# Performance work log

Measured on AMD Instinct MI355X. Metric: run time of the kernel, lower is better.

Reference implementation:

```python
"""One inference step of a hybrid autoregressive decoder trunk (DEPTH layers) run for a prompt group
and a sample group that share the same weights.

Per layer (post-norm, DeepNorm residual scaling, adaLN conditioning from c):
  shift1, scale1, gate1, shift2, scale2, gate2 = split(silu(c) @ w_ada + b_ada)
  u = x * (1 + scale1) + shift1                      # shared input of both token mixers
  z = u @ w_in  -> [pool | q | f | i | out_gate | gate_A | gate_B] column partition
  A: causal multi-scale pooling (windows 2,4,8,16 on four channel groups, cumulative-sum form),
     (mean - token) -> per-group linear map -> per-channel scale
  B: HGRN2 recurrence per head: f = lb + (1-lb)*sigmoid(f_in), S_t = diag(f_t) S_{t-1} + (1-f_t) i_t^T,
     o_t = S_t^T silu(q_t), per-head RMSNorm, swish output gate (chunkwise, exact per token)
  merged = sigmoid(gate_A) * (A @ w_a) + sigmoid(gate_B) * (B @ w_b);  mix = merged @ w_out
  x = LayerNorm(ALPHA * x + gate1 * mix)
  x = LayerNorm(ALPHA * x + gate2 * SwiGLU(x * (1 + scale2) + shift2))

Inputs
  x_prompt   (BATCH, SEQ, D_MODEL)            positions 0..SEQ-1
  x_sample   (DEC_BATCH, DEC_SEQ, D_MODEL)    positions PAST_LEN..PAST_LEN+DEC_SEQ-1
  state_pool (DEPTH, DEC_BATCH, POOL_BUF, D_POOL)                 last POOL_BUF pooling-input rows
  state_hgrn (DEPTH, DEC_BATCH, N_HEADS, HEAD_DIM, HEAD_DIM)      HGRN2 matrix state
  c_prompt   (BATCH, D_MODEL), c_sample (DEC_BATCH, D_MODEL)
  per-layer weights with a leading DEPTH axis
Returns the tuple
  (y_prompt        (BATCH, SEQ, D_MODEL),
   y_sample        (DEC_BATCH, DEC_SEQ, D_MODEL),
   new_pool_prompt (DEPTH, BATCH, POOL_BUF, D_POOL),
   new_hgrn_prompt (DEPTH, BATCH, N_HEADS, HEAD_DIM, HEAD_DIM),
   new_pool_sample (DEPTH, DEC_BATCH, POOL_BUF, D_POOL),
   new_hgrn_sample (DEPTH, DEC_BATCH, N_HEADS, HEAD_DIM, HEAD_DIM))
"""
import jax, jax.numpy as jnp
from jax import lax

D_MODEL = 1024
BATCH = 8
SEQ = 2048
DEPTH = 1
DEC_BATCH = 128
DEC_SEQ = 8
PAST_LEN = 16384

POOL_WINDOWS = (2, 4, 8, 16)
N_POOL_GROUPS = len(POOL_WINDOWS)
POOL_GROUP = D_MODEL // 8
D_POOL = N_POOL_GROUPS * POOL_GROUP
POOL_BUF = max(POOL_WINDOWS) - 1
HEAD_DIM = 128
D_HGRN = D_MODEL
N_HEADS = D_HGRN // HEAD_DIM
CHUNK = 64
D_FF = ((8 * D_MODEL // 3 + 255) // 256) * 256
D_IN = D_POOL + 4 * D_HGRN + 2 * D_MODEL
ALPHA = (2.0 * DEPTH) ** 0.25
BETA = (8.0 * DEPTH) ** -0.25
LN_EPS = 1e-5
RMS_EPS = 1e-6


def layer_norm(x, g, b):
    xf = x.astype(jnp.float32)
    mu = jnp.mean(xf, axis=-1, keepdims=True)
    var = jnp.mean(jnp.square(xf - mu), axis=-1, keepdims=True)
    return ((xf - mu) * lax.rsqrt(var + LN_EPS) * g + b).astype(x.dtype)


def pool_mixer(u, buf, start, w_pool_grp, pool_scale):
    """u: (B, L, D_POOL); buf: (B, POOL_BUF, D_POOL) rows preceding u. Trailing-window means
    (count = number of valid positions) minus the token, per-group linear map, per-channel scale."""
    L = u.shape[1]
    ext = jnp.concatenate([buf.astype(u.dtype), u], axis=1).astype(jnp.float32)
    cs = jnp.concatenate([jnp.zeros_like(ext[:, :1]), jnp.cumsum(ext, axis=1)], axis=1)
    end = cs[:, POOL_BUF + 1:]
    pos = start + jnp.arange(L)
    uf = u.astype(jnp.float32)
    outs = []
    for gi, w in enumerate(POOL_WINDOWS):
        sl = slice(gi * POOL_GROUP, (gi + 1) * POOL_GROUP)
        begin = cs[:, POOL_BUF + 1 - w: POOL_BUF + 1 - w + L, sl]
        cnt = jnp.minimum(pos + 1, w).astype(jnp.float32)[None, :, None]
        mean = (end[..., sl] - begin) / cnt
        outs.append(jnp.einsum('blc,cd->bld', mean - uf[..., sl], w_pool_grp[gi]))
    y = jnp.concatenate(outs, axis=-1) * pool_scale
    return y.astype(u.dtype), ext[:, -POOL_BUF:].astype(u.dtype)


def chunked_gated_recurrence(q, k, v, logf, s0):
    """Exact per-token recurrence S_t = diag(exp(logf_t)) S_{t-1} + k_t v_t^T, o_t = S_t^T q_t,
    evaluated chunkwise. q, k, logf: (B, L, H, K); v: (B, L, H, V); s0: (B, H, K, V)."""
    B, L, H, K = q.shape
    V = v.shape[-1]
    C = CHUNK if L % CHUNK == 0 else L
    N = L // C
    rs = lambda t: t.reshape(B, N, C, H, t.shape[-1])
    q, k, v, logf = rs(q), rs(k), rs(v), rs(logf)
    b = jnp.cumsum(logf, axis=2)
    qd = q * jnp.exp(b)
    kd = k * jnp.exp(-b)
    kt = k * jnp.exp(b[:, :, -1:] - b)
    causal = jnp.tril(jnp.ones((C, C), dtype=bool))
    att = jnp.where(causal, jnp.einsum('bnthk,bnshk->bnhts', qd, kd), 0.0)
    o_intra = jnp.einsum('bnhts,bnshv->bnthv', att, v)
    chunk_decay = jnp.moveaxis(jnp.exp(b[:, :, -1]), 1, 0)
    chunk_kv = jnp.moveaxis(jnp.einsum('bnshk,bnshv->bnhkv', kt, v), 1, 0)

    def step(s, inp):
        dec, kv = inp
        return dec[..., None] * s + kv, s

    s_final, s_starts = lax.scan(step, s0, (chunk_decay, chunk_kv))
    o_inter = jnp.einsum('bnthk,nbhkv->bnthv', qd, s_starts)
    return (o_intra + o_inter).reshape(B, L, H, V), s_final


def hgrn2_mixer(z_q, z_f, z_i, z_og, s0, lb, hgrn_norm_w):
    B, L, _ = z_q.shape
    f32 = jnp.float32
    heads = lambda t: t.reshape(B, L, N_HEADS, HEAD_DIM)
    q = heads(jax.nn.silu(z_q.astype(f32)))
    f = lb + (1.0 - lb) * jax.nn.sigmoid(z_f.astype(f32))
    k = heads(1.0 - f)
    logf = heads(jnp.log(f))
    v = heads(z_i.astype(f32))
    o, s_new = chunked_gated_recurrence(q, k, v, logf, s0.astype(f32))
    o = o * lax.rsqrt(jnp.mean(jnp.square(o), axis=-1, keepdims=True) + RMS_EPS)
    o = o.reshape(B, L, D_HGRN) * hgrn_norm_w * jax.nn.silu(z_og.astype(f32))
    return o.astype(z_q.dtype), s_new.astype(s0.dtype)


def trunk_layer(x, c, pool_buf, hgrn_s, start, lb,
                w_ada, b_ada, w_in, w_pool_grp, pool_scale, hgrn_norm_w,
                w_a, w_b, w_out, ln1_g, ln1_b, w_gate, w_up, w_down, ln2_g, ln2_b):
    mod = jax.nn.silu(c) @ w_ada + b_ada
    sh1, sc1, g1, sh2, sc2, g2 = jnp.split(mod[:, None, :], 6, axis=-1)
    u = x * (1 + sc1) + sh1
    z = u @ w_in
    z_pool, z_q, z_f, z_i, z_og, z_ga, z_gb = jnp.split(
        z, [D_POOL, D_POOL + D_HGRN, D_POOL + 2 * D_HGRN, D_POOL + 3 * D_HGRN,
            D_POOL + 4 * D_HGRN, D_POOL + 4 * D_HGRN + D_MODEL], axis=-1)
    y_pool, new_buf = pool_mixer(z_pool, pool_buf, start, w_pool_grp, pool_scale)
    y_hgrn, new_s = hgrn2_mixer(z_q, z_f, z_i, z_og, hgrn_s, lb, hgrn_norm_w)
    merged = jax.nn.sigmoid(z_ga) * (y_pool @ w_a) + jax.nn.sigmoid(z_gb) * (y_hgrn @ w_b)
    x = layer_norm(ALPHA * x + g1 * (merged @ w_out), ln1_g, ln1_b)
    h = x * (1 + sc2) + sh2
    ffn = (jax.nn.silu(h @ w_gate) * (h @ w_up)) @ w_down
    x = layer_norm(ALPHA * x + g2 * ffn, ln2_g, ln2_b)
    return x, new_buf, new_s


def setup_inputs(seed: int = 0) -> dict:
    key = jax.random.key(seed)
    ks = jax.random.split(key, 24)
    nrm = lambda k, shape, s: jax.random.normal(k, shape, jnp.float32) * s
    Dl = DEPTH
    return {
        "x_prompt": nrm(ks[0], (BATCH, SEQ, D_MODEL), 1.0),
        "x_sample": nrm(ks[1], (DEC_BATCH, DEC_SEQ, D_MODEL), 1.0),
        "state_pool": nrm(ks[2], (Dl, DEC_BATCH, POOL_BUF, D_POOL), 1.0),
        "state_hgrn": nrm(ks[3], (Dl, DEC_BATCH, N_HEADS, HEAD_DIM, HEAD_DIM), 0.5),
        "c_prompt": nrm(ks[4], (BATCH, D_MODEL), 1.0),
        "c_sample": nrm(ks[5], (DEC_BATCH, D_MODEL), 1.0),
        "w_ada": nrm(ks[6], (Dl, D_MODEL, 6 * D_MODEL), 0.5 * D_MODEL ** -0.5),
        "b_ada": nrm(ks[7], (Dl, 6 * D_MODEL), 0.01),
        "w_in": nrm(ks[8], (Dl, D_MODEL, D_IN), D_MODEL ** -0.5),
        "w_pool_grp": nrm(ks[9], (Dl, N_POOL_GROUPS, POOL_GROUP, POOL_GROUP), POOL_GROUP ** -0.5),
        "pool_scale": 1.0 + nrm(ks[10], (Dl, D_POOL), 0.1),
        "lb_logits": nrm(ks[11], (Dl + 1, D_HGRN), 0.1),
        "hgrn_norm_w": 1.0 + nrm(ks[12], (Dl, D_HGRN), 0.1),
        "w_a": nrm(ks[13], (Dl, D_POOL, D_MODEL), BETA * D_POOL ** -0.5),
        "w_b": nrm(ks[14], (Dl, D_HGRN, D_MODEL), BETA * D_HGRN ** -0.5),
        "w_out": nrm(ks[15], (Dl, D_MODEL, D_MODEL), BETA * D_MODEL ** -0.5),
        "ln1_g": 1.0 + nrm(ks[16], (Dl, D_MODEL), 0.1),
        "ln1_b": nrm(ks[17], (Dl, D_MODEL), 0.01),
        "w_gate": nrm(ks[18], (Dl, D_MODEL, D_FF), D_MODEL ** -0.5),
        "w_up": nrm(ks[19], (Dl, D_MODEL, D_FF), D_MODEL ** -0.5),
        "w_down": nrm(ks[20], (Dl, D_FF, D_MODEL), BETA * D_FF ** -0.5),
        "ln2_g": 1.0 + nrm(ks[21], (Dl, D_MODEL), 0.1),
        "ln2_b": nrm(ks[22], (Dl, D_MODEL), 0.01),
    }


def reference(x_prompt, x_sample, state_pool, state_hgrn, c_prompt, c_sample,
              w_ada, b_ada, w_in, w_pool_grp, pool_scale, lb_logits, hgrn_norm_w,
              w_a, w_b, w_out, ln1_g, ln1_b, w_gate, w_up, w_down, ln2_g, ln2_b):
    lb_all = jnp.cumsum(jax.nn.softmax(lb_logits.astype(jnp.float32), axis=0), axis=0)
    xp, xs = x_prompt, x_sample
    pool_p, hgrn_p, pool_s, hgrn_s = [], [], [], []
    for l in range(DEPTH):
        params = (w_ada[l], b_ada[l], w_in[l], w_pool_grp[l], pool_scale[l], hgrn_norm_w[l],
                  w_a[l], w_b[l], w_out[l], ln1_g[l], ln1_b[l], w_gate[l], w_up[l], w_down[l],
                  ln2_g[l], ln2_b[l])
        buf0 = jnp.zeros((xp.shape[0], POOL_BUF, D_POOL), xp.dtype)
        s0 = jnp.zeros((xp.shape[0], N_HEADS, HEAD_DIM, HEAD_DIM), state_hgrn.dtype)
        xp, bp, sp = trunk_layer(xp, c_prompt, buf0, s0, 0, lb_all[l], *params)
        xs, bs, ss = trunk_layer(xs, c_sample, state_pool[l], state_hgrn[l], PAST_LEN, lb_all[l], *params)
        pool_p.append(bp)
        hgrn_p.append(sp)
        pool_s.append(bs)
        hgrn_s.append(ss)
    return (xp, xs, jnp.stack(pool_p), jnp.stack(hgrn_p), jnp.stack(pool_s), jnp.stack(hgrn_s))
```

## Files before the change

kernel.hip:

```cpp
#include <hip/hip_runtime.h>
#include <hip/hip_cooperative_groups.h>
#include <cstdio>
namespace cg = cooperative_groups;

#ifndef N_LAUNCH_MODE
#define N_LAUNCH_MODE 0
#endif

constexpr int DM = 1024, NTOK = 17408, NPTOK = 16384, SEQ = 2048, NBP = 8, NBS = 128, DSEQ = 8;
constexpr int DIN = 6656, DFF = 2816, DPOOL = 512, NH = 8, HD = 128, PBUF = 15, NMODC = 6144;
constexpr float ALPHA = 1.1892071150027210f;
constexpr float LN_EPS = 1e-5f, RMS_EPS = 1e-6f;
constexpr int NSEG = 4, SEGLEN = SEQ / NSEG, CH = 64, NCHSEG = SEGLEN / CH;
constexpr size_t O_YP = 0, O_YS = 16777216, O_PP = 17825792, O_HP = 17887232, O_PS = 18935808, O_HS = 19918848;
constexpr size_t S35 = 35651584;
constexpr size_t WS_WIN = 0, WS_WADA = 13631488, WS_WEFF = 26214400, WS_WB = 27262976, WS_WOUT = 29360128, WS_WGU = 31457280,
                 WS_WDN = 42991616, WS_CACT = 48758784, WS_MOD = 49283072, WS_QS = 55574528, WS_ZF = WS_QS + S35, WS_OG = WS_ZF + S35,
                 WS_VV = WS_OG + S35, WS_GB = WS_VV + S35, WS_DMB = WS_GB + S35, WS_NEED = WS_VV + 98041856;
constexpr size_t WS_SLOC = 0, WS_SDEC = 16777216;
constexpr int LDS_BYTES = 131072 + 16;
constexpr size_t WS_BAR = 260571136;
#define DIAG 0
#if DIAG
#define DG(x) (x)
// ... 110 lines not shown
            for (int b = 0; b < 2; ++b)
#pragma unroll
                for (int m = 0; m < 4; ++m)
#pragma unroll
                    for (int n = 0; n < 2; ++n) acc[a][b][m][n] = (f32x4){0.f, 0.f, 0.f, 0.f};
        cur = nxt; cA = nA; cB = nB; ++ui;
    }
    PG8_WAIT_V(0);
    if (wr == 0) PG8_BAR;
    PG8_BAR;
    if constexpr (Epi::AFTER_DRAIN) { E.fused(acc, cur, wr, wc, fr, fq, lds, wid, lane); S.done(cur); }
#undef PG8_SA
#undef PG8_SB
#undef PG8_STAGE
#undef PG8_LDA
#undef PG8_LDB
#undef PG8_MMA
#undef PG8_WAIT_V
#undef PG8_WAIT_L
#undef PG8_BAR
#undef PG8_SCHED
}
}

using pg8::bf16_t; using pg8::bf16x8; using pg8::f32x4; using pg8::u32x4; using pg8::u32x2; using pg8::cvt_pk_bf16;
#define LAS __attribute__((address_space(3)))

__device__ __forceinline__ float sigm(float x) { return __builtin_amdgcn_rcpf(1.f + __expf(-x)); }
__device__ __forceinline__ float silu_(float x) { return x * sigm(x); }
__device__ __forceinline__ float bf2f(unsigned b) { return __uint_as_float(b << 16); }
__device__ __forceinline__ bf16_t f2bf(float f) { unsigned u = __float_as_uint(f); u += 0x7FFFu + ((u >> 16) & 1u); return (bf16_t)(u >> 16); }
__device__ __forceinline__ int mrow_of(int tok) { return tok < NPTOK ? (tok >> 11) : 8 + ((tok - NPTOK) >> 3); }
__device__ __forceinline__ u32x4 pack8(const f32x4 a, const f32x4 b) { u32x4 r; r[0] = cvt_pk_bf16(a[0], a[1]); r[1] = cvt_pk_bf16(a[2], a[3]); r[2] = cvt_pk_bf16(b[0], b[1]); r[3] = cvt_pk_bf16(b[2], b[3]); return r; }
__device__ __forceinline__ void unpack8(const u32x4 r, f32x4& a, f32x4& b) {
    a[0] = bf2f(r[0] & 0xffffu); a[1] = __uint_as_float(r[0] & 0xffff0000u); a[2] = bf2f(r[1] & 0xffffu); a[3] = __uint_as_float(r[1] & 0xffff0000u);
    b[0] = bf2f(r[2] & 0xffffu); b[1] = __uint_as_float(r[2] & 0xffff0000u); b[2] = bf2f(r[3] & 0xffffu); b[3] = __uint_as_float(r[3] & 0xffff0000u); }

#define EPI_LOOP_ROWS _Pragma("unroll") for (int ai = 0; ai < 2; ++ai) _Pragma("unroll") for (int m = 0; m < 4; ++m)
struct EpiAda {
    static constexpr bool PERM = false, AFTER_DRAIN = false;
    float* C; const float* bias;
    __device__ __forceinline__ void operator()(const f32x4 (&acc)[2][2][4][2], const pg8::Unit& u, int wr, int wc, int fr, int fq) const {
        const int row0 = u.pm * 256 + wr * 64 + fr, col0 = u.pn * 256 + wc * 32 + 4 * fq;
        EPI_LOOP_ROWS { float* rowp = C + (size_t)(row0 + ai * 128 + m * 16) * NMODC + col0;
#pragma unroll
            for (int bj = 0; bj < 2; ++bj)
#pragma unroll
                for (int n = 0; n < 2; ++n) *(f32x4*)(rowp + bj * 128 + n * 16) = acc[ai][bj][m][n] + *(const f32x4*)(bias + col0 + bj * 128 + n * 16); }
    }
};
struct EpiZ {
    static constexpr bool PERM = true, AFTER_DRAIN = false;
    float* zp; bf16_t *qs, *zf, *vv, *og, *ga, *gb; const float* nw;
    __device__ __forceinline__ void operator()(const f32x4 (&acc)[2][2][4][2], const pg8::Unit& u, int wr, int wc, int fr, int fq) const {
        const int row0 = u.pm * 256 + wr * 64 + fr;
        if (u.pn < 2) {
            const int col0 = u.pn * 256 + wc * 32 + 8 * fq;
            EPI_LOOP_ROWS { float* rowp = zp + (size_t)(row0 + ai * 128 + m * 16) * DPOOL + col0;
#pragma unroll
                for (int bj = 0; bj < 2; ++bj) { *(f32x4*)(rowp + bj * 128) = acc[ai][bj][m][0]; *(f32x4*)(rowp + bj * 128 + 4) = acc[ai][bj][m][1]; } }
            return;
        }
        const int seg = (u.pn - 2) >> 2, col0 = ((u.pn - 2) & 3) * 256 + wc * 32 + 8 * fq;
        bf16_t* dst = seg == 0 ? qs : seg == 1 ? zf : seg == 2 ? vv : seg == 3 ? og : seg == 4 ? ga : gb;
        f32x4 w0[2], w1[2];
#pragma unroll
        for (int bj = 0; bj < 2; ++bj) { w0[bj] = (f32x4){1.f, 1.f, 1.f, 1.f}; w1[bj] = w0[bj]; if (seg == 3) { w0[bj] = *(const f32x4*)(nw + col0 + bj * 128); w1[bj] = *(const f32x4*)(nw + col0 + bj * 128 + 4); } }
        EPI_LOOP_ROWS { bf16_t* rowp = dst + (size_t)(row0 + ai * 128 + m * 16) * DM + col0;
#pragma unroll
            for (int bj = 0; bj < 2; ++bj) { f32x4 v0 = acc[ai][bj][m][0], v1 = acc[ai][bj][m][1];
                if (seg == 0 || seg == 3) {
#pragma unroll
                    for (int i = 0; i < 4; ++i) { v0[i] = silu_(v0[i]) * w0[bj][i]; v1[i] = silu_(v1[i]) * w1[bj][i]; }
                } else if (seg >= 4) {
#pragma unroll
                    for (int i = 0; i < 4; ++i) { v0[i] = sigm(v0[i]); v1[i] = sigm(v1[i]); }
                }
                *(u32x4*)(rowp + bj * 128) = pack8(v0, v1); } }
    }
};
struct EpiP {
    static constexpr bool PERM = true, AFTER_DRAIN = false;
    float* tmp; const bf16_t* ga;
    __device__ __forceinline__ void operator()(const f32x4 (&acc)[2][2][4][2], const pg8::Unit& u, int wr, int wc, int fr, int fq) const {
        const int row0 = u.pm * 256 + wr * 64 + fr, col0 = u.pn * 256 + wc * 32 + 8 * fq;
        EPI_LOOP_ROWS { const size_t ro = (size_t)(row0 + ai * 128 + m * 16) * DM + col0;
#pragma unroll
            for (int bj = 0; bj < 2; ++bj) { f32x4 g0, g1; unpack8(*(const u32x4*)(ga + ro + bj * 128), g0, g1);
                *(f32x4*)(tmp + ro + bj * 128) = acc[ai][bj][m][0] * g0; *(f32x4*)(tmp + ro + bj * 128 + 4) = acc[ai][bj][m][1] * g1; } }
    }
};
struct EpiM {
    static constexpr bool PERM = true, AFTER_DRAIN = false;
    const float* tmp; const bf16_t* gb; bf16_t* mrg;
    __device__ __forceinline__ void operator()(const f32x4 (&acc)[2][2][4][2], const pg8::Unit& u, int wr, int wc, int fr, int fq) const {
        const int row0 = u.pm * 256 + wr * 64 + fr, col0 = u.pn * 256 + wc * 32 + 8 * fq;
        EPI_LOOP_ROWS { const size_t ro = (size_t)(row0 + ai * 128 + m * 16) * DM + col0;
#pragma unroll
            for (int bj = 0; bj < 2; ++bj) { f32x4 g0, g1; unpack8(*(const u32x4*)(gb + ro + bj * 128), g0, g1);
                const f32x4 t0 = *(const f32x4*)(tmp + ro + bj * 128), t1 = *(const f32x4*)(tmp + ro + bj * 128 + 4);
                *(u32x4*)(mrg + ro + bj * 128) = pack8(t0 + acc[ai][bj][m][0] * g0, t1 + acc[ai][bj][m][1] * g1); } }
    }
};
struct EpiRes {
    static constexpr bool PERM = false, AFTER_DRAIN = false;
    const float* resp; const float* ress; const float* mod; int goff; float* r;
    __device__ __forceinline__ void operator()(const f32x4 (&acc)[2][2][4][2], const pg8::Unit& u, int wr, int wc, int fr, int fq) const {
        const int row0 = u.pm * 256 + wr * 64 + fr, col0 = u.pn * 256 + wc * 32 + 4 * fq;
        EPI_LOOP_ROWS { const int row = row0 + ai * 128 + m * 16; const float* xr = row < NPTOK ? resp + (size_t)row * DM : ress + (size_t)(row - NPTOK) * DM;
            const float* gr = mod + (size_t)mrow_of(row) * NMODC + goff + col0; float* rr = r + (size_t)row * DM + col0;
#pragma unroll
            for (int bj = 0; bj < 2; ++bj)
#pragma unroll
                for (int n = 0; n < 2; ++n) { const int o = bj * 128 + n * 16; *(f32x4*)(rr + o) = *(const f32x4*)(xr + col0 + o) * ALPHA + *(const f32x4*)(gr + o) * acc[ai][bj][m][n]; } }
    }
};
struct EpiGU {
    static constexpr bool PERM = true, AFTER_DRAIN = false;
    bf16_t* act;
    __device__ __forceinline__ void operator()(const f32x4 (&acc)[2][2][4][2], const pg8::Unit& u, int wr, int wc, int fr, int fq) const {
        const int row0 = u.pm * 256 + wr * 64 + fr, col0 = (u.pn * 256 + wc * 32 + 8 * fq) >> 1;
        EPI_LOOP_ROWS { bf16_t* rowp = act + (size_t)(row0 + ai * 128 + m * 16) * DFF + col0;
#pragma unroll
            for (int bj = 0; bj < 2; ++bj) { const f32x4 g = acc[ai][bj][m][0], up = acc[ai][bj][m][1]; u32x2 o;
                o[0] = cvt_pk_bf16(silu_(g[0]) * up[0], silu_(g[1]) * up[1]); o[1] = cvt_pk_bf16(silu_(g[2]) * up[2], silu_(g[3]) * up[3]);
                *(u32x2*)(rowp + bj * 64) = o; } }
    }
};
__device__ void transpose_job(const float* __restrict__ src, int K, int N, bf16_t* __restrict__ dst, int mode, LAS float* tile, int& job, int G) {
    const int tid = threadIdx.x, ntn = N / 256, ntiles = (K / 64) * ntn;
    for (int t = 0; t < ntiles; ++t, ++job) {
        if ((job % G) != (int)blockIdx.x) continue;
        const int k0 = (t / ntn) * 64, n0 = (t % ntn) * 256;
        { const int r = tid >> 4, c4 = tid & 15; f32x4 v[2][4];
#pragma unroll
          for (int rr = 0; rr < 2; ++rr)
#pragma unroll
              for (int q = 0; q < 4; ++q) v[rr][q] = *(const f32x4*)(src + (size_t)(k0 + r + rr * 32) * N + n0 + q * 64 + c4 * 4);
#pragma unroll
          for (int rr = 0; rr < 2; ++rr)
#pragma unroll
              for (int q = 0; q < 4; ++q)
#pragma unroll
                  for (int i = 0; i < 4; ++i) tile[(r + rr * 32) * 257 + q * 64 + c4 * 4 + i] = v[rr][q][i]; }
        __syncthreads();
        { const int k8 = tid & 7;
#pragma unroll
          for (int q = 0; q < 4; ++q) { const int nr = (tid >> 3) + 64 * q; float v[8];
#pragma unroll
              for (int i = 0; i < 8; ++i) v[i] = tile[(k8 * 8 + i) * 257 + nr];
              const int n = n0 + nr; const int nd = mode == 0 ? n : ((n >> 2) * 8 + (n & 3) + (mode == 2 ? 4 : 0));
              u32x4 o; o[0] = cvt_pk_bf16(v[0], v[1]); o[1] = cvt_pk_bf16(v[2], v[3]); o[2] = cvt_pk_bf16(v[4], v[5]); o[3] = cvt_pk_bf16(v[6], v[7]);
              *(u32x4*)(dst + (size_t)nd * K + k0 + k8 * 8) = o; } }
        __syncthreads();
    }
}
__device__ void phase_prep(const Params& p, LAS unsigned char* lds) {
    const int G = gridDim.x, tid = threadIdx.x; unsigned char* ws = p.ws;
    LAS float* tile = (LAS float*)lds;
    int job = 0;
    transpose_job(p.in[6], DM, NMODC, (bf16_t*)(ws + WS_WADA), 0, tile, job, G);
    transpose_job(p.in[8], DM, DIN, (bf16_t*)(ws + WS_WIN), 0, tile, job, G);
    transpose_job(p.in[14], DM, DM, (bf16_t*)(ws + WS_WB), 0, tile, job, G);
    transpose_job(p.in[15], DM, DM, (bf16_t*)(ws + WS_WOUT), 0, tile, job, G);
    transpose_job(p.in[18], DM, DFF, (bf16_t*)(ws + WS_WGU), 1, tile, job, G);
    transpose_job(p.in[19], DM, DFF, (bf16_t*)(ws + WS_WGU), 2, tile, job, G);
    transpose_job(p.in[20], DFF, DM, (bf16_t*)(ws + WS_WDN), 0, tile, job, G);
    { const float* wg = p.in[9]; const float* ps = p.in[10]; const float* wa = p.in[13]; bf16_t* weff = (bf16_t*)(ws + WS_WEFF);
      for (int it = 0; it < 256; ++it, ++job) {
          if ((job % G) != (int)blockIdx.x) continue;
          const int g = it >> 6, cb = (it >> 1) & 31, nb = it & 1, n = nb * 512 + tid;
          float a[4] = {0.f, 0.f, 0.f, 0.f};
          const float* wap = wa + (size_t)(g * 128) * DM + n; const float* wgp = wg + (size_t)(g * 128 + cb * 4) * 128; const float* psp = ps + g * 128;
#pragma unroll 16
          for (int d = 0; d < 128; ++d) { const float w = wap[(size_t)d * DM] * psp[d];
#pragma unroll
              for (int i = 0; i < 4; ++i) a[i] += wgp[i * 128 + d] * w; }
          u32x2 o; o[0] = cvt_pk_bf16(a[0], a[1]); o[1] = cvt_pk_bf16(a[2], a[3]);
          *(u32x2*)(weff + (size_t)n * DPOOL + g * 128 + cb * 4) = o; } }
    { bf16_t* ca = (bf16_t*)(ws + WS_CACT);
      for (int i = blockIdx.x * 512 + tid; i < 256 * DM / 8; i += G * 512) { const int row = i >> 7, c8 = (i & 127) * 8; u32x4 o = {0u, 0u, 0u, 0u};
          if (row < 136) { const float* s = row < 8 ? p.in[4] + (size_t)row * DM + c8 : p.in[5] + (size_t)(row - 8) * DM + c8; const f32x4 a = *(const f32x4*)s, b = *(const f32x4*)(s + 4);
              o[0] = cvt_pk_bf16(silu_(a[0]), silu_(a[1])); o[1] = cvt_pk_bf16(silu_(a[2]), silu_(a[3])); o[2] = cvt_pk_bf16(silu_(b[0]), silu_(b[1])); o[3] = cvt_pk_bf16(silu_(b[2]), silu_(b[3])); }
          *(u32x4*)(ca + (size_t)row * DM + c8) = o; } }
}
__device__ void phase_u(const Params& p) {
    const float* mod = (const float*)(p.ws + WS_MOD); bf16_t* u = (bf16_t*)(p.out + O_HS);
    for (int i = blockIdx.x * 512 + threadIdx.x; i < NTOK * DM / 8; i += gridDim.x * 512) { const int tok = i >> 7, c8 = (i & 127) * 8;
        const float* xr = tok < NPTOK ? p.in[0] + (size_t)tok * DM + c8 : p.in[1] + (size_t)(tok - NPTOK) * DM + c8; const float* mr = mod + (size_t)mrow_of(tok) * NMODC + c8;
// ... 138 lines not shown
                if (fr == 0) *(LAS float*)(lds + L_RED + ((wid & 1) * 64 + ti * 16 + fq * 4 + j) * 4) = q; }
        }
        { float d[4];
#pragma unroll
          for (int j = 0; j < 4; ++j) d[j] = *(const LAS float*)(lds + L_DEC + (crow + j) * 4);
#pragma unroll
          for (int n = 0; n < 8; ++n) {
#pragma unroll
              for (int j = 0; j < 4; ++j) S[n][j] *= d[j];
#pragma unroll
              for (int k = 0; k < 2; ++k) S[n] = MFMA16(LDSV(L_KT + ((wid * 16 + fr) * TS_ + k * 32 + fq * 8) * 2), LDSV(L_VT + ((n * 16 + fr) * TS_ + k * 32 + fq * 8) * 2), S[n]);
              if (n & 1) __builtin_amdgcn_sched_barrier(0); } }
        __syncthreads();
        if (PASSB) {
#pragma unroll
            for (int n = 0; n < 8; ++n) { u32x2 w; w[0] = cvt_pk_bf16(S[n][0], S[n][1]); w[1] = cvt_pk_bf16(S[n][2], S[n][3]); *(LAS u32x2*)(lds + L_ST + ((n * 16 + fr) * QS_ + crow) * 2) = w; }
#pragma unroll
            for (int j = 0; j < 4; ++j) { const int t = ti * 16 + fq * 4 + j;
                const float ri = rsqrtf((*(const LAS float*)(lds + L_RED + t * 4) + *(const LAS float*)(lds + L_RED + (64 + t) * 4)) * (1.f / HD) + RMS_EPS);
#pragma unroll
                for (int n = 0; n < 4; ++n) *(LAS bf16_t*)(lds + L_VT + (t * 128 + ((wid & 1) * 4 + n) * 16 + fr) * 2) = f2bf(o[n][j] * ri); }
            __syncthreads();
#pragma unroll
            for (int i = 0; i < 2; ++i) { const u32x4 yv = *(const LAS u32x4*)(lds + L_VT + ((ptok + 32 * i) * 128 + pch) * 2); f32x4 y0, y1, g0, g1; unpack8(yv, y0, y1); unpack8(cg_[i], g0, g1);
                *(u32x4*)(yh + (size_t)(tok0 + ptok + 32 * i) * DM + h * HD + pch) = pack8(y0 * g0, y1 * g1); }
        }
    }
    if (PASSB) {
        if (seg == NSEG - 1) { float* dst = p.out + O_HP + (size_t)(b * NH + h) * HD * HD + crow * HD + fr;
#pragma unroll
            for (int n = 0; n < 8; ++n)
#pragma unroll
                for (int j = 0; j < 4; ++j) dst[j * HD + n * 16] = S[n][j] * DG(1.00837f); }
    } else {
        float* sl = sloc + (size_t)((b * NH + h) * NSEG + seg) * HD * HD + crow * HD + fr;
#pragma unroll
        for (int n = 0; n < 8; ++n)
#pragma unroll
            for (int j = 0; j < 4; ++j) sl[j * HD + n * 16] = S[n][j];
        if (tg == 0) sdec[((b * NH + h) * NSEG + seg) * HD + c] = segtot;
    }
}
constexpr int L2_Q = 0, L2_K = 4096, L2_F = 8192, L2_V = 12288, L2_OG = 16384, L2_PO = 20480, L2_RED = 36864;
__device__ void hgrn_sample_item(const Params& p, LAS unsigned char* lds, int bs, int h) {
    const int tid = threadIdx.x, v = tid & 127, cq = tid >> 7, lane = tid & 63, wid = tid >> 6;
    const bf16_t* qs = (const bf16_t*)(p.ws + WS_QS); const bf16_t* zf = (const bf16_t*)(p.ws + WS_ZF); const bf16_t* vv = (const bf16_t*)(p.ws + WS_VV); const bf16_t* og = (const bf16_t*)(p.ws + WS_OG);
    bf16_t* yh = (bf16_t*)p.out;
    const float* s0 = p.in[3] + (size_t)(bs * NH + h) * HD * HD; float* s1 = p.out + O_HS + (size_t)(bs * NH + h) * HD * HD;
    float S[32];
#pragma unroll
    for (int i = 0; i < 32; ++i) S[i] = s0[(cq * 32 + i) * HD + v];
    __syncthreads();
    { const float l0 = p.in[11][h * HD + v], l1 = p.in[11][DM + h * HD + v]; const float lbv = sigm(l0 - l1), oml = 1.f - lbv;
#pragma unroll
      for (int r = 0; r < 2; ++r) { const int t = cq * 2 + r; const size_t gi = (size_t)(NPTOK + bs * DSEQ + t) * DM + h * HD + v; const float sg = sigm(bf2f(zf[gi]));
          *(LAS float*)(lds + L2_Q + (t * 128 + v) * 4) = bf2f(qs[gi]); *(LAS float*)(lds + L2_K + (t * 128 + v) * 4) = oml * (1.f - sg); *(LAS float*)(lds + L2_F + (t * 128 + v) * 4) = lbv + oml * sg;
          *(LAS float*)(lds + L2_V + (t * 128 + v) * 4) = bf2f(vv[gi]); *(LAS float*)(lds + L2_OG + (t * 128 + v) * 4) = bf2f(og[gi]); } }
    __syncthreads();
#pragma unroll 1
    for (int t = 0; t < DSEQ; ++t) { const float vt = *(const LAS float*)(lds + L2_V + (t * 128 + v) * 4); float po = 0.f;
#pragma unroll
        for (int i4 = 0; i4 < 8; ++i4) { const int co = (t * 128 + cq * 32 + i4 * 4) * 4;
            const f32x4 f = *(const LAS f32x4*)(lds + L2_F + co), k = *(const LAS f32x4*)(lds + L2_K + co), q = *(const LAS f32x4*)(lds + L2_Q + co);
#pragma unroll
            for (int i = 0; i < 4; ++i) { S[i4 * 4 + i] = f[i] * S[i4 * 4 + i] + k[i] * vt; po += S[i4 * 4 + i] * q[i]; } }
        *(LAS float*)(lds + L2_PO + ((t * 4 + cq) * 128 + v) * 4) = po; }
#pragma unroll
    for (int i = 0; i < 32; ++i) s1[(cq * 32 + i) * HD + v] = S[i] * DG(1.01265f);
    __syncthreads();
    float ov[2];
#pragma unroll
    for (int r = 0; r < 2; ++r) { const int t = cq * 2 + r; float o = 0.f;
#pragma unroll
        for (int g = 0; g < 4; ++g) o += *(const LAS float*)(lds + L2_PO + ((t * 4 + g) * 128 + v) * 4);
        ov[r] = o; float q = o * o;
#pragma unroll
        for (int s = 32; s; s >>= 1) q += __shfl_xor(q, s);
        if (lane == 0) *(LAS float*)(lds + L2_RED + (t * 2 + (wid & 1)) * 4) = q; }
    __syncthreads();
#pragma unroll
    for (int r = 0; r < 2; ++r) { const int t = cq * 2 + r; const float ri = rsqrtf((*(const LAS float*)(lds + L2_RED + (t * 2) * 4) + *(const LAS float*)(lds + L2_RED + (t * 2 + 1) * 4)) * (1.f / HD) + RMS_EPS);
        yh[(size_t)(NPTOK + bs * DSEQ + t) * DM + h * HD + v] = f2bf(ov[r] * ri * *(const LAS float*)(lds + L2_OG + (t * 128 + v) * 4)); }
}
#define XB_TMO      128
#define XB_XCNT(j)  (256  + 64 * (j))
#define XB_XSUB(j)  (1280 + 64 * (j))
#define XB_XGEN(j)  (2304 + 64 * (j))
#define XB_TOP      3328
#define XB_TOPGEN   3392
#define XCD_BAR_WORDS 3456
#define XB_SPIN_CAP (1u << 18)

__device__ __forceinline__ unsigned xb_ld(unsigned* p)              { return __hip_atomic_load(p, __ATOMIC_RELAXED, __HIP_MEMORY_SCOPE_AGENT); }
__device__ __forceinline__ unsigned xb_add(unsigned* p, unsigned v) { return __hip_atomic_fetch_add(p, v, __ATOMIC_RELAXED, __HIP_MEMORY_SCOPE_AGENT); }
__device__ __forceinline__ unsigned xb_xcc_id() { return (unsigned)__builtin_amdgcn_s_getreg((3 << 11) | 20) & 0xFu; }
#define XB_SPIN(cond, bar) do { unsigned _sp = 0; while (cond) { __builtin_amdgcn_s_sleep(1); \
    if ((++_sp & 255u) == 0u) { if (xb_ld(&(bar)[XB_TMO])) break; if (_sp > XB_SPIN_CAP) { atomicAdd(&(bar)[XB_TMO], 1u); break; } } } } while (0)

struct XcdBarrier {
    unsigned* bar; unsigned x;
    volatile LAS unsigned* st;
};

__device__ __forceinline__ XcdBarrier xcd_barrier_post(unsigned* bar, volatile LAS unsigned* st) {
    XcdBarrier b; b.bar = bar; b.x = xb_xcc_id(); b.st = st;
    if (threadIdx.x == 0) (void)xb_add(&bar[XB_XCNT(b.x)], 1u);
    return b;
}
__device__ __forceinline__ void xcd_barrier_complete(unsigned* bar, unsigned x, unsigned& nloc, unsigned& nx) {
    const unsigned G = gridDim.x * gridDim.y * gridDim.z;
    unsigned sum, cnt, mine, sp = 0u;
    for (;;) {
        sum = 0u; cnt = 0u; mine = 0u;
#pragma unroll
        for (unsigned j = 0; j < 16; ++j) { const unsigned c = xb_ld(&bar[XB_XCNT(j)]); sum += c; cnt += (c > 0u) ? 1u : 0u; mine = (j == x) ? c : mine; }
        if (sum == G) break;
        __builtin_amdgcn_s_sleep(1);
        if ((++sp & 255u) == 0u) { if (xb_ld(&bar[XB_TMO])) break; if (sp > XB_SPIN_CAP) { atomicAdd(&bar[XB_TMO], 1u); break; } }
    }
    nloc = mine > 0u ? mine : 1u; nx = cnt > 0u ? cnt : 1u;
}

__device__ __forceinline__ void xcd_barrier(const XcdBarrier& b) {
    asm volatile("s_waitcnt vmcnt(0)" ::: "memory");
    __syncthreads();
    if (threadIdx.x == 0) {
        unsigned* bar = b.bar;
        __builtin_amdgcn_s_waitcnt(0);
        unsigned nloc = b.st[0], nx = b.st[1];
        if (nloc == 0u) { xcd_barrier_complete(bar, b.x, nloc, nx); b.st[0] = nloc; b.st[1] = nx; }
        const unsigned old = xb_add(&bar[XB_XSUB(b.x)], 1u);
        const unsigned gen = old / nloc;
        if (old + 1u == (gen + 1u) * nloc) {
            __builtin_amdgcn_fence(__ATOMIC_RELEASE, "agent");
            asm volatile("s_waitcnt vmcnt(0)" ::: "memory");
            const unsigned og = xb_add(&bar[XB_TOP], 1u);
            const unsigned tg = og / nx;
            if (og + 1u == (tg + 1u) * nx) xb_add(&bar[XB_TOPGEN], 1u);
            else XB_SPIN(xb_ld(&bar[XB_TOPGEN]) == tg, bar);
            __builtin_amdgcn_fence(__ATOMIC_ACQUIRE, "agent");
            xb_add(&bar[XB_XGEN(b.x)], 1u);
            asm volatile("s_waitcnt vmcnt(0)" ::: "memory");
        } else {
            XB_SPIN(xb_ld(&bar[XB_XGEN(b.x)]) == gen, bar);
            __builtin_amdgcn_fence(__ATOMIC_ACQUIRE, "agent");
            asm volatile("s_waitcnt vmcnt(0)" ::: "memory");
        }
    }

    __syncthreads();
}
constexpr int N_PHASES = 12;
template <int PH> __device__ __forceinline__ void run_phase(const Params& p, LAS unsigned char* lds) {
    unsigned char* ws = p.ws; const int G = gridDim.x, bid = blockIdx.x;
    float* mod = (float*)(ws + WS_MOD);
    if constexpr (PH == 0) phase_prep(p, lds);
    else if constexpr (PH == 1) { pg8::Gemm g{(const bf16_t*)(ws + WS_CACT), (const bf16_t*)(ws + WS_WADA), 256, NMODC, DM}; pg8::StaticOrder S; S.init(256, NMODC, G, bid);
        EpiAda E{mod, p.in[7]}; pg8::gemm_phase(lds, g, S, E); }
    else if constexpr (PH == 2) phase_u(p);
    else if constexpr (PH == 3) { pg8::Gemm g{(const bf16_t*)(p.out + O_HS), (const bf16_t*)(ws + WS_WIN), NTOK, DIN, DM}; pg8::StaticOrder S; S.init(NTOK, DIN, G, bid);
        EpiZ E{p.out, (bf16_t*)(ws + WS_QS), (bf16_t*)(ws + WS_ZF), (bf16_t*)(ws + WS_VV), (bf16_t*)(ws + WS_OG), (bf16_t*)((unsigned char*)p.out + S35), (bf16_t*)(ws + WS_GB), p.in[12]};
        pg8::gemm_phase(lds, g, S, E); }
    else if constexpr (PH == 4) { phase_pool(p);
        for (int it = bid; it < NBP * NH * (NSEG - 1); it += G) hgrn_item<false>(p, lds, it / (NH * (NSEG - 1)), (it / (NSEG - 1)) % NH, it % (NSEG - 1)); }
    else if constexpr (PH == 5) {
        for (int it = bid; it < NBP * NH * NSEG + NBS * NH; it += G) {
            if (it < NBP * NH * NSEG) hgrn_item<true>(p, lds, it / (NH * NSEG), (it / NSEG) % NH, it % NSEG);
            else { const int s = it - NBP * NH * NSEG; hgrn_sample_item(p, lds, s >> 3, s & 7); } } }
    else if constexpr (PH == 6) { pg8::StaticOrder S; S.init(NTOK, DM, G, bid);
#if !defined(P6) || P6 == 0
        { pg8::Gemm g{(const bf16_t*)(ws + WS_DMB), (const bf16_t*)(ws + WS_WEFF), NTOK, DM, DPOOL}; EpiP E{(float*)(ws + WS_QS), (const bf16_t*)((unsigned char*)p.out + S35)}; pg8::gemm_phase(lds, g, S, E); }
#endif
#if !defined(P6) || P6 == 1
        { pg8::Gemm g{(const bf16_t*)p.out, (const bf16_t*)(ws + WS_WB), NTOK, DM, DM}; EpiM E{(const float*)(ws + WS_QS), (const bf16_t*)(ws + WS_GB), (bf16_t*)(ws + WS_VV)}; pg8::gemm_phase(lds, g, S, E); }
#endif
    }
    else if constexpr (PH == 7) { pg8::Gemm g{(const bf16_t*)(ws + WS_VV), (const bf16_t*)(ws + WS_WOUT), NTOK, DM, DM}; pg8::StaticOrder S; S.init(NTOK, DM, G, bid);
        EpiRes E{p.in[0], p.in[1], mod, 2 * DM, p.out}; pg8::gemm_phase(lds, g, S, E); }
    else if constexpr (PH == 8) phase_ln<true>(p);
    else if constexpr (PH == 9) { pg8::Gemm g{(const bf16_t*)(ws + WS_OG), (const bf16_t*)(ws + WS_WGU), NTOK, 2 * DFF, DM}; pg8::StaticOrder S; S.init(NTOK, 2 * DFF, G, bid);
        EpiGU E{(bf16_t*)(ws + WS_VV)}; pg8::gemm_phase(lds, g, S, E); }
    else if constexpr (PH == 10) { pg8::Gemm g{(const bf16_t*)(ws + WS_VV), (const bf16_t*)(ws + WS_WDN), NTOK, DM, DFF}; pg8::StaticOrder S; S.init(NTOK, DM, G, bid);
        const float* x1 = (const float*)(ws + WS_QS); EpiRes E{x1, x1 + (size_t)NPTOK * DM, mod, 5 * DM, p.out}; pg8::gemm_phase(lds, g, S, E); }
    else phase_ln<false>(p);
}
#if N_LAUNCH_MODE == 0
#define RUN_PHASE(PH) { const __attribute__((address_space(4))) Params* q_ = kp; asm volatile("" : "+s"(q_)); const Params lp_ = *(const Params*)q_; run_phase<PH>(lp_, lds); }
#define PHASE_SYNC(PH) RUN_PHASE(PH) xcd_barrier(xb);
__global__ __launch_bounds__(512, 2) void mega(Params p) {
    extern __shared__ __attribute__((aligned(16))) unsigned char shm[];
    LAS unsigned char* lds = (LAS unsigned char*)shm;
#if defined(__HIP_DEVICE_COMPILE__)
    cg::grid_group grid = cg::this_grid();
    const __attribute__((address_space(4))) Params* kp = (const __attribute__((address_space(4))) Params*)__builtin_amdgcn_kernarg_segment_ptr();
    LAS unsigned* stw = (LAS unsigned*)(lds + 131072);
    if (threadIdx.x == 0) { stw[0] = 0u; stw[1] = 0u; stw[2] = 0u; stw[3] = 0u; }
    __syncthreads();
    const XcdBarrier xb = xcd_barrier_post((unsigned*)(p.ws + WS_BAR), (volatile LAS unsigned*)stw);
    RUN_PHASE(0) grid.sync();
    PHASE_SYNC(1) PHASE_SYNC(2) PHASE_SYNC(3) PHASE_SYNC(4) PHASE_SYNC(5) PHASE_SYNC(6) PHASE_SYNC(7) PHASE_SYNC(8) PHASE_SYNC(9) PHASE_SYNC(10)
    RUN_PHASE(11)
#endif
}
#else
template <int PH> __global__ __launch_bounds__(512, 2) void mega(Params p) {
    extern __shared__ __attribute__((aligned(16))) unsigned char shm[];
    run_phase<PH>(p, (LAS unsigned char*)shm);
}
template <int PH> static void launch_phase(const Params& p, int grid, hipStream_t stream) {
    static bool attr = false;
    if (!attr) { (void)hipFuncSetAttribute((const void*)mega<PH>, hipFuncAttributeMaxDynamicSharedMemorySize, LDS_BYTES); attr = true; }
    hipLaunchKernelGGL(mega<PH>, dim3(grid), dim3(512), LDS_BYTES, stream, p);
}
#endif

extern "C" void kernel_launch(void* const* d_in, const int* in_sizes, int n_in, void* d_out, int out_size, void* d_ws, size_t ws_size, hipStream_t stream) {
    static int grid_blocks = 0;
    if (!grid_blocks) {
        int dev = 0, cus = 0, per_cu = 0;
        (void)hipGetDevice(&dev); (void)hipDeviceGetAttribute(&cus, hipDeviceAttributeMultiprocessorCount, dev);
#if N_LAUNCH_MODE == 0
        if (hipFuncSetAttribute((const void*)mega, hipFuncAttributeMaxDynamicSharedMemorySize, LDS_BYTES) != hipSuccess) fprintf(stderr, "hipFuncSetAttribute failed\n");
        if (hipOccupancyMaxActiveBlocksPerMultiprocessor(&per_cu, (const void*)mega, 512, LDS_BYTES) != hipSuccess || per_cu < 1) { fprintf(stderr, "occupancy query: %d\n", per_cu); per_cu = 1; }
        (void)hipGetLastError();
#else
        per_cu = 1;
#endif
        grid_blocks = cus * per_cu;
        if (ws_size < WS_BAR + 16384 || n_in != 23) fprintf(stderr, "kernel_launch: ws_size %zu < %zu or n_in %d != 23\n", ws_size, (size_t)WS_NEED, n_in);
    }
    Params p{};
    for (int i = 0; i < 23; ++i) p.in[i] = (const float*)d_in[i];
    p.out = (float*)d_out; p.ws = (unsigned char*)d_ws;
#if N_LAUNCH_MODE == 0
    (void)hipMemsetAsync((unsigned char*)d_ws + WS_BAR, 0, XCD_BAR_WORDS * sizeof(unsigned), stream);
    void* args[] = {&p};
    hipError_t e = hipLaunchCooperativeKernel((const void*)mega, dim3(grid_blocks), dim3(512), args, LDS_BYTES, stream);
    if (e != hipSuccess) fprintf(stderr, "cooperative launch failed: %s (grid %d)\n", hipGetErrorString(e), grid_blocks);
#else
    launch_phase<0>(p, grid_blocks, stream); launch_phase<1>(p, grid_blocks, stream); launch_phase<2>(p, grid_blocks, stream); launch_phase<3>(p, grid_blocks, stream);
    launch_phase<4>(p, grid_blocks, stream); launch_phase<5>(p, grid_blocks, stream); launch_phase<6>(p, grid_blocks, stream); launch_phase<7>(p, grid_blocks, stream);
    launch_phase<8>(p, grid_blocks, stream); launch_phase<9>(p, grid_blocks, stream); launch_phase<10>(p, grid_blocks, stream); launch_phase<11>(p, grid_blocks, stream);
#endif
}
```

Baseline: 1.337 ms.

## Split N=1024 GEMM phases into 256-row tiles plus small 64x64 tail GEMMs

The N=1024 GEMMs in phases 6, 7 and 10 now cover only the 16384 prompt rows with the big 256x256 tiled path. The remaining 1024 sample rows are handled by a new 64x64 small_gemm with a double-buffered LDS pipeline, followed by per-fragment epilogue helpers. The aim is to even out the tile count across workgroups, since 17408 rows give a ragged 68 row-tiles by 4 column-tiles against the grid size. The trade-off is an extra serial pass of 256 small tiles after the main GEMM, which may leave many workgroups idle, plus new epilogue code paths to keep correct.

```diff
diff --git a/kernel.hip b/kernel.hip
--- a/kernel.hip
+++ b/kernel.hip
@@ -216,6 +216,8 @@
 struct EpiP {
     static constexpr bool PERM = true, AFTER_DRAIN = false;
     float* tmp; const bf16_t* ga;
+    __device__ __forceinline__ void small4(int row, int col, const f32x4 v) const { const size_t ro = (size_t)row * DM + col; const u32x2 g = *(const u32x2*)(ga + ro);
+        f32x4 gf; gf[0] = bf2f(g[0] & 0xffffu); gf[1] = __uint_as_float(g[0] & 0xffff0000u); gf[2] = bf2f(g[1] & 0xffffu); gf[3] = __uint_as_float(g[1] & 0xffff0000u); *(f32x4*)(tmp + ro) = v * gf; }
     __device__ __forceinline__ void operator()(const f32x4 (&acc)[2][2][4][2], const pg8::Unit& u, int wr, int wc, int fr, int fq) const {
         const int row0 = u.pm * 256 + wr * 64 + fr, col0 = u.pn * 256 + wc * 32 + 8 * fq;
         EPI_LOOP_ROWS { const size_t ro = (size_t)(row0 + ai * 128 + m * 16) * DM + col0;
@@ -227,6 +229,9 @@
 struct EpiM {
     static constexpr bool PERM = true, AFTER_DRAIN = false;
     const float* tmp; const bf16_t* gb; bf16_t* mrg;
+    __device__ __forceinline__ void small4(int row, int col, const f32x4 v) const { const size_t ro = (size_t)row * DM + col; const u32x2 g = *(const u32x2*)(gb + ro);
+        f32x4 gf; gf[0] = bf2f(g[0] & 0xffffu); gf[1] = __uint_as_float(g[0] & 0xffff0000u); gf[2] = bf2f(g[1] & 0xffffu); gf[3] = __uint_as_float(g[1] & 0xffff0000u);
+        const f32x4 t = *(const f32x4*)(tmp + ro) + v * gf; u32x2 o; o[0] = cvt_pk_bf16(t[0], t[1]); o[1] = cvt_pk_bf16(t[2], t[3]); *(u32x2*)(mrg + ro) = o; }
     __device__ __forceinline__ void operator()(const f32x4 (&acc)[2][2][4][2], const pg8::Unit& u, int wr, int wc, int fr, int fq) const {
         const int row0 = u.pm * 256 + wr * 64 + fr, col0 = u.pn * 256 + wc * 32 + 8 * fq;
         EPI_LOOP_ROWS { const size_t ro = (size_t)(row0 + ai * 128 + m * 16) * DM + col0;
@@ -239,6 +244,8 @@
 struct EpiRes {
     static constexpr bool PERM = false, AFTER_DRAIN = false;
     const float* resp; const float* ress; const float* mod; int goff; float* r;
+    __device__ __forceinline__ void small4(int row, int col, const f32x4 v) const { const float* xr = row < NPTOK ? resp + (size_t)row * DM : ress + (size_t)(row - NPTOK) * DM;
+        *(f32x4*)(r + (size_t)row * DM + col) = *(const f32x4*)(xr + col) * ALPHA + *(const f32x4*)(mod + (size_t)mrow_of(row) * NMODC + goff + col) * v; }
     __device__ __forceinline__ void operator()(const f32x4 (&acc)[2][2][4][2], const pg8::Unit& u, int wr, int wc, int fr, int fq) const {
         const int row0 = u.pm * 256 + wr * 64 + fr, col0 = u.pn * 256 + wc * 32 + 4 * fq;
         EPI_LOOP_ROWS { const int row = row0 + ai * 128 + m * 16; const float* xr = row < NPTOK ? resp + (size_t)row * DM : ress + (size_t)(row - NPTOK) * DM;
@@ -543,6 +550,39 @@
     for (int r = 0; r < 2; ++r) { const int t = cq * 2 + r; const float ri = rsqrtf((*(const LAS float*)(lds + L2_RED + (t * 2) * 4) + *(const LAS float*)(lds + L2_RED + (t * 2 + 1) * 4)) * (1.f / HD) + RMS_EPS);
         yh[(size_t)(NPTOK + bs * DSEQ + t) * DM + h * HD + v] = f2bf(ov[r] * ri * *(const LAS float*)(lds + L2_OG + (t * 128 + v) * 4)); }
 }
+template <class Epi> __device__ void small_gemm(LAS unsigned char* lds, const bf16_t* __restrict__ A, const bf16_t* __restrict__ Bt, int K, int tm, int tn, const Epi& E) {
+    const int tid = threadIdx.x, wid = tid >> 6, lane = tid & 63, fr = lane & 15, fq = lane >> 4;
+    const int row0 = NPTOK + tm * 64, col0 = tn * 64;
+    const bf16_t* Ab = A + (size_t)row0 * K + (size_t)(tid >> 5) * K + (tid & 31) * 8; const bf16_t* Bb = Bt + (size_t)col0 * K + (size_t)(tid >> 5) * K + (tid & 31) * 8;
+    const int loff = (tid >> 5) * 512 + (((tid & 31) ^ ((tid >> 5) & 15)) << 4);
+    u32x4 ra[4], rb[4];
+    f32x4 acc[2]; acc[0] = (f32x4){0.f, 0.f, 0.f, 0.f}; acc[1] = acc[0];
+    const int nk = K >> 8;
+#pragma unroll
+    for (int i = 0; i < 4; ++i) { ra[i] = *(const u32x4*)(Ab + (size_t)(16 * i) * K); rb[i] = *(const u32x4*)(Bb + (size_t)(16 * i) * K); }
+    __syncthreads();
+#pragma unroll
+    for (int i = 0; i < 4; ++i) { *(LAS u32x4*)(lds + loff + i * 8192) = ra[i]; *(LAS u32x4*)(lds + 32768 + loff + i * 8192) = rb[i]; }
+    __syncthreads();
+    const int arow = (wid & 3) * 16 + fr, brow = (wid >> 2) * 32 + fr;
+    for (int t = 0; t < nk; ++t) {
+        const int buf = (t & 1) * 65536;
+        if (t + 1 < nk) {
+#pragma unroll
+            for (int i = 0; i < 4; ++i) { ra[i] = *(const u32x4*)(Ab + (size_t)(16 * i) * K + (t + 1) * 256); rb[i] = *(const u32x4*)(Bb + (size_t)(16 * i) * K + (t + 1) * 256); } }
+#pragma unroll
+        for (int kk = 0; kk < 8; ++kk) { const int sw = ((kk * 4 + fq) ^ fr) << 4;
+            const bf16x8 a = *(const LAS bf16x8*)(lds + buf + arow * 512 + sw);
+#pragma unroll
+            for (int s2 = 0; s2 < 2; ++s2) { const bf16x8 bb = *(const LAS bf16x8*)(lds + buf + 32768 + (brow + s2 * 16) * 512 + sw); acc[s2] = __builtin_amdgcn_mfma_f32_16x16x32_bf16(bb, a, acc[s2], 0, 0, 0); } }
+        if (t + 1 < nk) {
+#pragma unroll
+            for (int i = 0; i < 4; ++i) { *(LAS u32x4*)(lds + (buf ^ 65536) + loff + i * 8192) = ra[i]; *(LAS u32x4*)(lds + (buf ^ 65536) + 32768 + loff + i * 8192) = rb[i]; } }
+        __syncthreads();
+    }
+#pragma unroll
+    for (int s2 = 0; s2 < 2; ++s2) E.small4(row0 + arow, col0 + (wid >> 2) * 32 + s2 * 16 + fq * 4, acc[s2]);
+}
 #define XB_TMO      128
 #define XB_XCNT(j)  (256  + 64 * (j))
 #define XB_XSUB(j)  (1280 + 64 * (j))
@@ -628,21 +668,21 @@
         for (int it = bid; it < NBP * NH * NSEG + NBS * NH; it += G) {
             if (it < NBP * NH * NSEG) hgrn_item<true>(p, lds, it / (NH * NSEG), (it / NSEG) % NH, it % NSEG);
             else { const int s = it - NBP * NH * NSEG; hgrn_sample_item(p, lds, s >> 3, s & 7); } } }
-    else if constexpr (PH == 6) { pg8::StaticOrder S; S.init(NTOK, DM, G, bid);
-#if !defined(P6) || P6 == 0
-        { pg8::Gemm g{(const bf16_t*)(ws + WS_DMB), (const bf16_t*)(ws + WS_WEFF), NTOK, DM, DPOOL}; EpiP E{(float*)(ws + WS_QS), (const bf16_t*)((unsigned char*)p.out + S35)}; pg8::gemm_phase(lds, g, S, E); }
-#endif
-#if !defined(P6) || P6 == 1
-        { pg8::Gemm g{(const bf16_t*)p.out, (const bf16_t*)(ws + WS_WB), NTOK, DM, DM}; EpiM E{(const float*)(ws + WS_QS), (const bf16_t*)(ws + WS_GB), (bf16_t*)(ws + WS_VV)}; pg8::gemm_phase(lds, g, S, E); }
-#endif
-    }
-    else if constexpr (PH == 7) { pg8::Gemm g{(const bf16_t*)(ws + WS_VV), (const bf16_t*)(ws + WS_WOUT), NTOK, DM, DM}; pg8::StaticOrder S; S.init(NTOK, DM, G, bid);
-        EpiRes E{p.in[0], p.in[1], mod, 2 * DM, p.out}; pg8::gemm_phase(lds, g, S, E); }
+    else if constexpr (PH == 6) { pg8::StaticOrder S; S.init(NPTOK, DM, G, bid);
+        const EpiP EP{(float*)(ws + WS_QS), (const bf16_t*)((unsigned char*)p.out + S35)}; const EpiM EM{(const float*)(ws + WS_QS), (const bf16_t*)(ws + WS_GB), (bf16_t*)(ws + WS_VV)};
+        { pg8::Gemm g{(const bf16_t*)(ws + WS_DMB), (const bf16_t*)(ws + WS_WEFF), NPTOK, DM, DPOOL}; pg8::gemm_phase(lds, g, S, EP); }
+        { pg8::Gemm g{(const bf16_t*)p.out, (const bf16_t*)(ws + WS_WB), NPTOK, DM, DM}; pg8::gemm_phase(lds, g, S, EM); }
+        for (int it = bid; it < 256; it += G) { small_gemm(lds, (const bf16_t*)(ws + WS_DMB), (const bf16_t*)(ws + WS_WEFF), DPOOL, it >> 4, it & 15, EP);
+            small_gemm(lds, (const bf16_t*)p.out, (const bf16_t*)(ws + WS_WB), DM, it >> 4, it & 15, EM); } }
+    else if constexpr (PH == 7) { pg8::Gemm g{(const bf16_t*)(ws + WS_VV), (const bf16_t*)(ws + WS_WOUT), NPTOK, DM, DM}; pg8::StaticOrder S; S.init(NPTOK, DM, G, bid);
+        const EpiRes E{p.in[0], p.in[1], mod, 2 * DM, p.out}; pg8::gemm_phase(lds, g, S, E);
+        for (int it = bid; it < 256; it += G) small_gemm(lds, (const bf16_t*)(ws + WS_VV), (const bf16_t*)(ws + WS_WOUT), DM, it >> 4, it & 15, E); }
     else if constexpr (PH == 8) phase_ln<true>(p);
     else if constexpr (PH == 9) { pg8::Gemm g{(const bf16_t*)(ws + WS_OG), (const bf16_t*)(ws + WS_WGU), NTOK, 2 * DFF, DM}; pg8::StaticOrder S; S.init(NTOK, 2 * DFF, G, bid);
         EpiGU E{(bf16_t*)(ws + WS_VV)}; pg8::gemm_phase(lds, g, S, E); }
-    else if constexpr (PH == 10) { pg8::Gemm g{(const bf16_t*)(ws + WS_VV), (const bf16_t*)(ws + WS_WDN), NTOK, DM, DFF}; pg8::StaticOrder S; S.init(NTOK, DM, G, bid);
-        const float* x1 = (const float*)(ws + WS_QS); EpiRes E{x1, x1 + (size_t)NPTOK * DM, mod, 5 * DM, p.out}; pg8::gemm_phase(lds, g, S, E); }
+    else if constexpr (PH == 10) { pg8::Gemm g{(const bf16_t*)(ws + WS_VV), (const bf16_t*)(ws + WS_WDN), NPTOK, DM, DFF}; pg8::StaticOrder S; S.init(NPTOK, DM, G, bid);
+        const float* x1 = (const float*)(ws + WS_QS); const EpiRes E{x1, x1 + (size_t)NPTOK * DM, mod, 5 * DM, p.out}; pg8::gemm_phase(lds, g, S, E);
+        for (int it = bid; it < 256; it += G) small_gemm(lds, (const bf16_t*)(ws + WS_VV), (const bf16_t*)(ws + WS_WDN), DFF, it >> 4, it & 15, E); }
     else phase_ln<false>(p);
 }
 #if N_LAUNCH_MODE == 0
```

Result: faster. 1.210 ms (-9.5%).
